# Optimization experiments

Hardware: AMD Instinct MI355X
Metric: run time of the kernel (lower is better)

## Reference

```python
"""Hybrid bidirectional encoder trunk (Hymba-style parallel head groups).

Each layer: x + W_out( concat[ diff_attention_branch * silu(g_a), spatial_gating_branch * silu(g_g) ] )
where all branch inputs come from ONE combined input projection of RMSNorm(x).
A final RMSNorm is applied after DEPTH layers. The same parameters are applied to two
request batches.

Inputs:  x_prompt (BATCH, SEQ, D_MODEL), x_sample (DEC_BATCH, DEC_SEQ, D_MODEL), weights.
Outputs: (y_prompt (BATCH, SEQ, D_MODEL), y_sample (DEC_BATCH, DEC_SEQ, D_MODEL)).
"""
import math
import jax, jax.numpy as jnp
from jax import lax
import numpy as np

D_MODEL = 1024
BATCH = 8
SEQ = 4096
DEPTH = 4
DEC_BATCH = 16
DEC_SEQ = 4096

D_ATT = D_MODEL // 2
N_ATT_HEADS = 4
ATT_HEAD_DIM = D_ATT // N_ATT_HEADS
QK_DIM = ATT_HEAD_DIM // 2
D_GMLP = D_MODEL - D_ATT
N_GMLP_GROUPS = 4
GMLP_GROUP_DIM = D_GMLP // N_GMLP_GROUPS
CHUNK = 128
Q_BLOCK = 128
EPS = 1e-6
D_IN = 4 * D_ATT + 3 * D_GMLP
SPLITS = (D_ATT, 2 * D_ATT, 3 * D_ATT, 4 * D_ATT,
          4 * D_ATT + D_GMLP, 4 * D_ATT + 2 * D_GMLP)


def rmsnorm(x, g):
    xf = x.astype(jnp.float32)
    ms = jnp.mean(xf * xf, axis=-1, keepdims=True)
    return (xf * lax.rsqrt(ms + EPS) * g.astype(jnp.float32)).astype(x.dtype)


def alibi_slopes(n):
    return jnp.asarray(np.array([2.0 ** (-8.0 * (i + 1) / n) for i in range(n)], dtype=np.float32))


def lambda_init_fn(layer_idx):
    return 0.8 - 0.6 * math.exp(-0.3 * layer_idx)


def diff_attention(q, k, v, lam, lam_init, sub_g):
    B, S = q.shape[0], q.shape[1]
    nblk = S // Q_BLOCK
    scale = QK_DIM ** -0.5
    slopes = alibi_slopes(N_ATT_HEADS)
    pos = jnp.arange(S)
    qb = q.reshape(B, nblk, Q_BLOCK, N_ATT_HEADS, 2, QK_DIM).transpose(1, 0, 2, 3, 4, 5)

    def one_block(args):
        q_blk, blk = args
        t = blk * Q_BLOCK + jnp.arange(Q_BLOCK)
        dist = jnp.abs(t[:, None] - pos[None, :]).astype(jnp.float32)
        bias = -slopes[:, None, None] * dist
        s = jnp.einsum('bqhcd,bshcd->bhcqs', q_blk, k).astype(jnp.float32) * scale
        p = jax.nn.softmax(s + bias[None, :, None], axis=-1)
        a = p[:, :, 0] - lam * p[:, :, 1]
        return jnp.einsum('bhqs,bshe->bqhe', a.astype(v.dtype), v)

    o = lax.map(one_block, (qb, jnp.arange(nblk)))
    o = o.transpose(1, 0, 2, 3, 4).reshape(B, S, N_ATT_HEADS, ATT_HEAD_DIM)
    o = rmsnorm(o, sub_g) * (1.0 - lam_init)
    return o.reshape(B, S, D_ATT)


def spatial_gating(u, vg, vnorm_g, w_s, b_s):
    B, S = u.shape[0], u.shape[1]
    nc = S // CHUNK
    vn = rmsnorm(vg, vnorm_g).reshape(B, nc, CHUNK, N_GMLP_GROUPS, GMLP_GROUP_DIM)
    sv = jnp.einsum('gts,bcsgd->bctgd', w_s, vn) + b_s.T[None, None, :, :, None]
    return u * sv.reshape(B, S, D_GMLP)


def hybrid_layer(x, l, norm_g, w_in, lambda_qk, subln_g, vnorm_g, w_s, b_s, w_out):
    B, S = x.shape[0], x.shape[1]
    h = rmsnorm(x, norm_g[l])
    z = jnp.einsum('bsd,de->bse', h, w_in[l])
    zq, zk, zv, g_att, u, vg, g_gm = jnp.split(z, SPLITS, axis=-1)
    q = zq.reshape(B, S, N_ATT_HEADS, 2, QK_DIM)
    k = zk.reshape(B, S, N_ATT_HEADS, 2, QK_DIM)
    v = zv.reshape(B, S, N_ATT_HEADS, ATT_HEAD_DIM)
    lam_init = lambda_init_fn(l)
    lq = lambda_qk[l].astype(jnp.float32)
    lam = jnp.exp(jnp.sum(lq[0] * lq[1])) - jnp.exp(jnp.sum(lq[2] * lq[3])) + lam_init
    att = diff_attention(q, k, v, lam, lam_init, subln_g[l]) * jax.nn.silu(g_att)
    sgu = spatial_gating(u, vg, vnorm_g[l], w_s[l], b_s[l]) * jax.nn.silu(g_gm)
    y = jnp.einsum('bse,ed->bsd', jnp.concatenate([att, sgu], axis=-1), w_out[l])
    return x + y


def trunk(x, norm_g, w_in, lambda_qk, subln_g, vnorm_g, w_s, b_s, w_out, final_g):
    for l in range(DEPTH):
        x = hybrid_layer(x, l, norm_g, w_in, lambda_qk, subln_g, vnorm_g, w_s, b_s, w_out)
    return rmsnorm(x, final_g)


def setup_inputs(seed: int = 0) -> dict:
    key = jax.random.key(seed)
    ks = jax.random.split(key, 12)
    f32 = jnp.float32
    x_prompt = jax.random.normal(ks[0], (BATCH, SEQ, D_MODEL), f32)
    x_sample = jax.random.normal(ks[1], (DEC_BATCH, DEC_SEQ, D_MODEL), f32)
    norm_g = 1.0 + 0.02 * jax.random.normal(ks[2], (DEPTH, D_MODEL), f32)
    w_in = jax.random.normal(ks[3], (DEPTH, D_MODEL, D_IN), f32) * D_MODEL ** -0.5
    lambda_qk = 0.1 * jax.random.normal(ks[4], (DEPTH, 4, QK_DIM), f32)
    subln_g = 1.0 + 0.02 * jax.random.normal(ks[5], (DEPTH, ATT_HEAD_DIM), f32)
    vnorm_g = 1.0 + 0.02 * jax.random.normal(ks[6], (DEPTH, D_GMLP), f32)
    w_s = jax.random.normal(ks[7], (DEPTH, N_GMLP_GROUPS, CHUNK, CHUNK), f32) * CHUNK ** -0.5
    b_s = 1.0 + 0.1 * jax.random.normal(ks[8], (DEPTH, N_GMLP_GROUPS, CHUNK), f32)
    w_out = jax.random.normal(ks[9], (DEPTH, D_MODEL, D_MODEL), f32) * D_MODEL ** -0.5
    final_g = 1.0 + 0.02 * jax.random.normal(ks[10], (D_MODEL,), f32)
    return {"x_prompt": x_prompt, "x_sample": x_sample, "norm_g": norm_g, "w_in": w_in,
            "lambda_qk": lambda_qk, "subln_g": subln_g, "vnorm_g": vnorm_g, "w_s": w_s,
            "b_s": b_s, "w_out": w_out, "final_g": final_g}


def reference(x_prompt, x_sample, norm_g, w_in, lambda_qk, subln_g, vnorm_g, w_s, b_s, w_out, final_g):
    y_prompt = trunk(x_prompt, norm_g, w_in, lambda_qk, subln_g, vnorm_g, w_s, b_s, w_out, final_g)
    y_sample = trunk(x_sample, norm_g, w_in, lambda_qk, subln_g, vnorm_g, w_s, b_s, w_out, final_g)
    return (y_prompt, y_sample)
```

## Files before the change

### kernel.hip

```cpp
#include <hip/hip_runtime.h>
#include <hip/hip_bf16.h>
#include <hip/hip_cooperative_groups.h>
#include <cstdio>
#include <cstdint>
#include <cmath>
namespace cg = cooperative_groups;
__device__ __forceinline__ int lane_now() { unsigned z; asm volatile("s_mov_b32 %0, 0" : "=s"(z)); return (int)__builtin_amdgcn_mbcnt_hi(~0u, __builtin_amdgcn_mbcnt_lo(~0u, z)); }
namespace pg8 {
#define PG8_LAS __attribute__((address_space(3)))
typedef unsigned short bf16_t;
typedef short bf16x8 __attribute__((ext_vector_type(8)));
typedef float f32x4 __attribute__((ext_vector_type(4)));
typedef unsigned u32x4 __attribute__((ext_vector_type(4)));
constexpr int BM = 256, BK = 64, HALF = 128, HTB = HALF * BK * 2  , STAGE_BYTES = 8 * HTB, NXCD = 8, WGM = 8;

__host__ __device__ __forceinline__ int lds_byte(int r, int c) { const int st = (r >> 4) * 2 + (c >> 5), rr = r & 15, cc = c & 31, ob = rr * 64 + cc * 2; return st * 1024 + (ob ^ (((ob >> 9) & 1) << 5)); }
__host__ __device__ __forceinline__ void stage_rc(int b, int& R, int& C) { const int st = b / 1024, sb = b % 1024, swz = sb ^ (((sb >> 9) & 1) << 5); R = (st >> 1) * 16 + swz / 64; C = (st & 1) * 32 + (swz % 64) / 2; }
__host__ __device__ __forceinline__ int perm32(int rho) { const int n = rho >> 4, i = rho & 15; return 8 * (i >> 2) + 4 * n + (i & 3); }

struct Unit { int pm, pn; };
struct Gemm { const bf16_t* A; const bf16_t* Bt; int M, N, K, lda, kjump; };

struct StaticOrder {
    int nM, nN, nwg, G, c;
// ... 145 lines not shown
            PG8_LDB(B0, 0, 0); PG8_SCHED; PG8_LDA(At, 0, 0); PG8_STAGE(PG8_SA(1, 1), a1 + hstepA, voffA);
            PG8_WAIT_L(8); PG8_BAR; PG8_WAIT_L(0); PG8_MMA(0, 0, At, B0); PG8_BAR; PG8_SCHED;
            PG8_LDB(B1, 0, 1); PG8_STAGE(PG8_SB(0, 0), b2, voffB);
            PG8_BAR; PG8_WAIT_L(0); PG8_MMA(0, 1, At, B1); PG8_BAR;
            PG8_LDA(At, 0, 1); PG8_STAGE(PG8_SA(0, 0), a2, voffA);
            PG8_BAR; PG8_WAIT_L(0); PG8_MMA(1, 0, At, B0); PG8_BAR; PG8_SCHED;
            PG8_STAGE(PG8_SB(0, 1), b2 + hstepB, voffB);
            PG8_WAIT_V(6); PG8_BAR; PG8_MMA(1, 1, At, B1); PG8_BAR;
            PG8_LDB(B0, 1, 0); PG8_SCHED; PG8_LDA(At, 1, 0); PG8_STAGE(PG8_SA(0, 1), a2 + hstepA, voffA);
            PG8_WAIT_L(8); PG8_BAR; PG8_WAIT_L(0); PG8_MMA(0, 0, At, B0); PG8_BAR; PG8_SCHED;
            PG8_LDB(B1, 1, 1); PG8_STAGE(PG8_SB(1, 0), b3, voffB);
            PG8_BAR; PG8_WAIT_L(0); PG8_MMA(0, 1, At, B1); PG8_BAR;
            PG8_LDA(At, 1, 1); PG8_STAGE(PG8_SA(1, 0), a3, voffA);
            PG8_BAR; PG8_WAIT_L(0); PG8_MMA(1, 0, At, B0); PG8_BAR; PG8_SCHED;
            PG8_STAGE(PG8_SB(1, 1), b3 + hstepB, voffB);
            PG8_WAIT_V(6); PG8_BAR; PG8_MMA(1, 1, At, B1); PG8_BAR;
            }
        }
        if constexpr (ALIGN_EPI) { if (wr == 0) PG8_BAR; }
        if constexpr (!Epi::AFTER_DRAIN) { E(acc, cur, wr, wc, fr, fq); S.done(cur); }
        if (!has_next) break;
#pragma unroll
        for (int a = 0; a < 2; ++a)
#pragma unroll
            for (int b = 0; b < 2; ++b)
#pragma unroll
                for (int m = 0; m < 4; ++m)
#pragma unroll
                    for (int n = 0; n < 2; ++n) acc[a][b][m][n] = (f32x4){0.f, 0.f, 0.f, 0.f};
        cur = nxt; cA = nA; cB = nB; ++ui;
        if constexpr (ALIGN_EPI) { if (wr == 1) PG8_BAR; }
    }
    PG8_WAIT_V(0);
    if constexpr (!ALIGN_EPI) { if (wr == 0) PG8_BAR; }
    PG8_BAR;
    if constexpr (Epi::AFTER_DRAIN) { E.fused(acc, cur, wr, wc, fr, fq, lds, wid, lane); S.done(cur); }
#undef PG8_KOFFA
#undef PG8_SA
#undef PG8_SB
#undef PG8_STAGE
#undef PG8_LDA
#undef PG8_LDB
#undef PG8_MMA
#undef PG8_WAIT_V
#undef PG8_WAIT_L
#undef PG8_BAR
#undef PG8_SCHED
}
}
namespace mix {
#define LAS __attribute__((address_space(3)))
typedef unsigned short bf16_t;
typedef short bf16x8 __attribute__((ext_vector_type(8)));
typedef short s16x4 __attribute__((ext_vector_type(4)));
typedef short v4i16_t __attribute__((ext_vector_type(4)));
typedef float f32x16 __attribute__((ext_vector_type(16)));
typedef float f32x4 __attribute__((ext_vector_type(4)));
typedef unsigned u32x4 __attribute__((ext_vector_type(4)));
typedef unsigned u32x2 __attribute__((ext_vector_type(2)));
typedef float f32x2_t __attribute__((ext_vector_type(2))); typedef __bf16 bf16x2_t __attribute__((ext_vector_type(2)));
constexpr int ZP = 3584, SEQ = 4096;
constexpr int KBUF = 32768;
constexpr int EXP = 132;
constexpr int QF_OFF = 98304;
constexpr int WSF_OFF = 131072;
constexpr float LOG2E = 1.4426950408889634f;
__device__ __forceinline__ int crow(int r, int hi) { return (r & 3) + 8 * (r >> 2) + 4 * hi; }
__device__ __forceinline__ unsigned cvtpk(float lo, float hi) { f32x2_t v = {lo, hi}; bf16x2_t b = __builtin_convertvector(v, bf16x2_t); return __builtin_bit_cast(unsigned, b); }
__device__ __forceinline__ float bf2f(unsigned short b) { return __uint_as_float((unsigned)b << 16); }
__device__ __forceinline__ float bflo(unsigned w) { return __uint_as_float(w << 16); }
__device__ __forceinline__ float bfhi(unsigned w) { return __uint_as_float(w & 0xffff0000u); }
__device__ __forceinline__ s16x4 vtr(const LAS unsigned char* p) { return __builtin_bit_cast(s16x4, __builtin_amdgcn_ds_read_tr16_b64_v4i16((LAS v4i16_t*)p)); }
__device__ __forceinline__ float swap32(float v) { auto rr = __builtin_amdgcn_permlane32_swap(__float_as_uint(v), __float_as_uint(v), false, false); return (__builtin_amdgcn_mbcnt_lo(~0u, 0u) & 32) ? __uint_as_float(rr[0]) : __uint_as_float(rr[1]); }
__device__ __forceinline__ float silu(float x) { return x * __builtin_amdgcn_rcpf(1.0f + __builtin_amdgcn_exp2f(-x * LOG2E)); }
__device__ __forceinline__ unsigned vtr_off(int lane, int cc, int t) {
    const int hi = lane >> 5, blk = (lane >> 4) & 1, q4 = (lane & 15) >> 2, p = lane & 3;
    return 256u * (4 * hi + 8 * t + q4) + 16u * (((cc ^ q4) << 2) | ((2 * blk + (p >> 1)) ^ (hi + 2 * t))) + 8u * (p & 1);
}
__device__ __forceinline__ void glds16(const void* gsrc, unsigned lds_dst) { unsigned keep;
    asm volatile("s_mov_b32 %0, m0\n\ts_mov_b32 m0, %2\n\ts_nop 0\n\tglobal_load_lds_dwordx4 %1, off\n\ts_mov_b32 m0, %0" : "=&s"(keep) : "v"(gsrc), "s"(lds_dst) : "memory"); }
__device__ __forceinline__ unsigned vst_off(int row, int ch) { return 256u * row + 16u * (ch ^ (((row & 3) << 2) | ((row >> 2) & 3))); }

__device__ __forceinline__ int att_tile(int i, int d0, int nl) { const int j = i - 2; const int tl = d0 - 1 - j, tr = d0 + i - nl; int t = (j < nl) ? tl : tr; t = (i < 2) ? d0 + i : t; return t; }
__device__ __forceinline__ void attn_unit(LAS unsigned char* lds, bf16_t* Z, int b, int h, int qb, float slope2, float lam, float oml, const float* subg, const int wave_in, const int W, const bool first, const bool has_next, const int bN, const int hN, const int qbN, bool dry = false) {
    int tid_ = wave_in * 64 + lane_now(); asm volatile("" : "+v"(tid_));
    const int tid = tid_, lane = tid & 63, r32 = lane & 31, hi = lane >> 5; const int wid = __builtin_amdgcn_readfirstlane(tid >> 6);
    const int c = wid >> 2, qs = wid & 3;
    const size_t rowbase = (size_t)b * SEQ;
    LAS unsigned char* qlds = lds + QF_OFF + wid * 4096 + lane * 16;
    { const bf16_t* Qw = Z + (rowbase + qb * 128 + qs * 32 + r32) * ZP + h * 128 + c * 64 + hi * 8;
      bf16x8 qt[4];
#pragma unroll
      for (int s = 0; s < 4; ++s) qt[s] = *(const bf16x8*)(Qw + s * 16);
      asm volatile("" : "+v"(qt[0]), "+v"(qt[1]), "+v"(qt[2]), "+v"(qt[3]));
#pragma unroll
      for (int s = 0; s < 4; ++s) *(LAS bf16x8*)(qlds + s * 1024) = qt[s]; }
    const int vrow0 = 8 * wid + (lane >> 4), vrow1 = vrow0 + 4;
    const bf16_t* vg0 = Z + (rowbase + vrow0) * ZP + 1024 + h * 128 + ((lane & 15) ^ (((vrow0 & 3) << 2) | ((vrow0 >> 2) & 3))) * 8;
    const bf16_t* vg1 = Z + (rowbase + vrow1) * ZP + 1024 + h * 128 + ((lane & 15) ^ (((vrow1 & 3) << 2) | ((vrow1 >> 2) & 3))) * 8;
    const bf16_t* kg0 = vg0 - 512; const bf16_t* kg1 = vg1 - 512;
    unsigned kaddr[4], vaddr[4][2];
#pragma unroll
    for (int s = 0; s < 4; ++s) kaddr[s] = vst_off(r32, c * 8 + 2 * s + hi);
#pragma unroll
    for (int cc = 0; cc < 4; ++cc) { vaddr[cc][0] = 49152u + vtr_off(lane, cc, 0); vaddr[cc][1] = 49152u + vtr_off(lane, cc, 1); }
    LAS float* wsf = (LAS float*)(lds + WSF_OFF) + wid * 64;
    const unsigned lds0 = (unsigned)(uintptr_t)lds;
    const int q0w = qb * 128 + qs * 32, qpos = q0w + r32;
    bf16x8 kaug[2];
    { u32x4 w; w.y = hi ? 0x00003F80u : 0u; w.z = 0u; w.w = 0u;
      const unsigned k0b = __float_as_uint((float)r32) >> 16, k1b = __float_as_uint((float)(32 + r32)) >> 16;
      w.x = hi ? 0x3F803F80u : (k0b | (k0b << 16)); kaug[0] = __builtin_bit_cast(bf16x8, w);
      w.x = hi ? 0x3F803F80u : (k1b | (k1b << 16)); kaug[1] = __builtin_bit_cast(bf16x8, w); }
    unsigned slw;
    { const unsigned sh = cvtpk(slope2, 0.f) & 0xffffu; const float shf = __uint_as_float(sh << 16); const unsigned sl = cvtpk(slope2 - shf, 0.f) & 0xffffu; slw = sh | (sl << 16); }
    bf16x8 ones; { u32x4 w; w.x = w.y = w.z = w.w = 0x3F803F80u; ones = __builtin_bit_cast(bf16x8, w); }
    f32x16 ol = f32x16{};
    const int d0 = 2 * qb;
    float mhat = 0.f; f32x16 o[4]; const f32x16 zero16 = f32x16{};
#pragma unroll
    for (int cc = 0; cc < 4; ++cc) o[cc] = f32x16{};
    const int nl = (d0 < W) ? d0 : W, nr = (62 - d0 < W) ? 62 - d0 : W, NT = 2 + nl + nr;
#define ATT_TILE(i) att_tile((i), d0, nl)
#define ATT_DMAK_(k0p, k1p, tile, slot) do { const size_t go = (size_t)(tile) * 64 * ZP; const unsigned bb = lds0 + (slot) * 16384 + wid * 2048; \
        glds16((k0p) + go, (unsigned)__builtin_amdgcn_readfirstlane(bb)); glds16((k1p) + go, (unsigned)__builtin_amdgcn_readfirstlane(bb + 1024)); } while (0)
#define ATT_DMAK(tile, slot) ATT_DMAK_(kg0, kg1, tile, slot)
#define ATT_DMAV_(v0p, v1p, tile, slot) do { const size_t go = (size_t)(tile) * 64 * ZP; const unsigned bb = lds0 + 49152 + (slot) * 16384 + wid * 2048; \
        glds16((v0p) + go, (unsigned)__builtin_amdgcn_readfirstlane(bb)); glds16((v1p) + go, (unsigned)__builtin_amdgcn_readfirstlane(bb + 1024)); } while (0)
#define ATT_DMAV(tile, slot) ATT_DMAV_(vg0, vg1, tile, slot)
#define ATT_BAR() do { asm volatile("s_waitcnt vmcnt(0)" ::: "memory"); __syncthreads(); } while (0)
#define ATT_BAR4() do { asm volatile("s_waitcnt vmcnt(4)" ::: "memory"); __syncthreads(); } while (0)
#define MX3(a, b, c) __builtin_fmaxf(__builtin_fmaxf((a), (b)), (c))
#define ATT_QAUG(dst, kvs) do { const float sg_ = ((kvs) <= q0w) ? 1.0f : -1.0f; const float x_ = __builtin_fmaf(sg_ * slope2, (float)((tile_) * 64 - qpos), -mhat); \
        const unsigned wa_ = cvtpk(x_, x_); const float r1_ = x_ - __uint_as_float(wa_ & 0xffff0000u); const unsigned wb_ = cvtpk(r1_, r1_); const float r2_ = r1_ - __uint_as_float(wb_ & 0xffff0000u); \
        const unsigned wc_ = cvtpk(r2_, 0.f); u32x4 w_; w_.x = hi ? ((wa_ & 0xffffu) | (wb_ & 0xffff0000u)) : (((kvs) <= q0w) ? slw : (slw ^ 0x80008000u)); w_.y = hi ? wc_ : 0u; w_.z = 0u; w_.w = 0u; dst = __builtin_bit_cast(bf16x8, w_); } while (0)
#define ATT_QK(tile, kslot) do { const int tile_ = (tile); const LAS unsigned char* kb_ = lds + (kslot) * 16384; bf16x8 kf_[8]; \
        _Pragma("unroll") for (int s = 0; s < 4; ++s) { kf_[2 * s] = *(const LAS bf16x8*)(kb_ + kaddr[s]); kf_[2 * s + 1] = *(const LAS bf16x8*)(kb_ + kaddr[s] + 8192); } \
        bf16x8 qf[4]; _Pragma("unroll") for (int s = 0; s < 4; ++s) qf[s] = *(const LAS bf16x8*)(qlds + s * 1024); \
        bf16x8 qa0_, qa1_; ATT_QAUG(qa0_, tile_ * 64); ATT_QAUG(qa1_, tile_ * 64 + 32); \
        s0 = __builtin_amdgcn_mfma_f32_32x32x16_bf16(kaug[0], qa0_, zero16, 0, 0, 0); s1 = __builtin_amdgcn_mfma_f32_32x32x16_bf16(kaug[1], qa1_, zero16, 0, 0, 0); \
        _Pragma("unroll") for (int s = 0; s < 4; ++s) { s0 = __builtin_amdgcn_mfma_f32_32x32x16_bf16(kf_[2 * s], qf[s], s0, 0, 0, 0); s1 = __builtin_amdgcn_mfma_f32_32x32x16_bf16(kf_[2 * s + 1], qf[s], s1, 0, 0, 0); } \
        if (tile_ == d0 + (qs >> 1)) { const float m2_ = -2.0f * slope2; \
            if (qs & 1) { _Pragma("unroll") for (int r = 0; r < 16; ++r) s1[r] = __builtin_fmaf(m2_, __builtin_fmaxf((float)(crow(r, hi) - r32), 0.f), s1[r]); } \
            else { _Pragma("unroll") for (int r = 0; r < 16; ++r) s0[r] = __builtin_fmaf(m2_, __builtin_fmaxf((float)(crow(r, hi) - r32), 0.f), s0[r]); } } } while (0)
#define ATT_ROWMAX(rm) do { float a_ = MX3(s0[0], s0[1], s1[0]), b_ = MX3(s0[2], s0[3], s1[1]); a_ = MX3(a_, s1[2], s1[3]); \
        _Pragma("unroll") for (int r = 4; r < 16; r += 4) { a_ = MX3(a_, s0[r], s0[r + 1]); b_ = MX3(b_, s0[r + 2], s0[r + 3]); a_ = MX3(a_, s1[r], s1[r + 1]); b_ = MX3(b_, s1[r + 2], s1[r + 3]); } \
        rm = __builtin_fmaxf(a_, b_); rm = __builtin_fmaxf(rm, swap32(rm)); } while (0)
#define ATT_RESC_CHECK(rm) do { if (__any(rm > 8.0f)) { const float dl = __builtin_fmaxf(rm, 0.f); mhat += dl; \
        _Pragma("unroll") for (int r = 0; r < 16; ++r) { s0[r] -= dl; s1[r] -= dl; } \
        const float f = __builtin_amdgcn_exp2f(-dl); wsf[r32] = f; resc = true; } } while (0)
#define ATT_EXP_PACK() do { \
        _Pragma("unroll") for (int r = 0; r < 16; ++r) { s0[r] = __builtin_amdgcn_exp2f(s0[r]); s1[r] = __builtin_amdgcn_exp2f(s1[r]); } \
        u32x4 w; \
        w.x = cvtpk(s0[0], s0[1]); w.y = cvtpk(s0[2], s0[3]); w.z = cvtpk(s0[4], s0[5]); w.w = cvtpk(s0[6], s0[7]); pf[0] = __builtin_bit_cast(bf16x8, w); \
        w.x = cvtpk(s0[8], s0[9]); w.y = cvtpk(s0[10], s0[11]); w.z = cvtpk(s0[12], s0[13]); w.w = cvtpk(s0[14], s0[15]); pf[1] = __builtin_bit_cast(bf16x8, w); \
        w.x = cvtpk(s1[0], s1[1]); w.y = cvtpk(s1[2], s1[3]); w.z = cvtpk(s1[4], s1[5]); w.w = cvtpk(s1[6], s1[7]); pf[2] = __builtin_bit_cast(bf16x8, w); \
        w.x = cvtpk(s1[8], s1[9]); w.y = cvtpk(s1[10], s1[11]); w.z = cvtpk(s1[12], s1[13]); w.w = cvtpk(s1[14], s1[15]); pf[3] = __builtin_bit_cast(bf16x8, w); } while (0)
#define ATT_RESC_APPLY() do { if (resc) { asm volatile("s_waitcnt lgkmcnt(0)" ::: "memory"); __builtin_amdgcn_wave_barrier(); \
        _Pragma("unroll") for (int k = 0; k < 4; ++k) { const f32x4 fv_ = *(const LAS f32x4*)(wsf + 8 * k + 4 * hi); \
            _Pragma("unroll") for (int cc = 0; cc < 4; ++cc) { o[cc][4 * k + 0] *= fv_[0]; o[cc][4 * k + 1] *= fv_[1]; o[cc][4 * k + 2] *= fv_[2]; o[cc][4 * k + 3] *= fv_[3]; } \
            ol[4 * k + 0] *= fv_[0]; ol[4 * k + 1] *= fv_[1]; ol[4 * k + 2] *= fv_[2]; ol[4 * k + 3] *= fv_[3]; } \
        asm volatile("s_waitcnt lgkmcnt(0)" ::: "memory"); __builtin_amdgcn_wave_barrier(); } } while (0)
#define ATT_VRD(dst, vb_, cc) do { _Pragma("unroll") for (int ks = 0; ks < 4; ++ks) { dst[2 * ks] = vtr(vb_ + vaddr[cc][0] + ks * 4096); dst[2 * ks + 1] = vtr(vb_ + vaddr[cc][1] + ks * 4096); } } while (0)
#define ATT_VF(src, ks) (bf16x8){src[2 * (ks)][0], src[2 * (ks)][1], src[2 * (ks)][2], src[2 * (ks)][3], src[2 * (ks) + 1][0], src[2 * (ks) + 1][1], src[2 * (ks) + 1][2], src[2 * (ks) + 1][3]}
#define ATT_PV(cc, src) do { _Pragma("unroll") for (int ks = 0; ks < 4; ++ks) o[cc] = __builtin_amdgcn_mfma_f32_32x32x16_bf16(pf[ks], ATT_VF(src, ks), o[cc], 0, 0, 0); } while (0)
    f32x16 s0, s1; bf16x8 pf[4]; bool resc = false;
    if (c == 0) __builtin_amdgcn_s_setprio(1);
    {
        if (first) { ATT_DMAK(ATT_TILE(0), 0); ATT_DMAV(ATT_TILE(0), 0); ATT_DMAK(ATT_TILE(1), 1); }
        { const int i2 = (2 < NT) ? 2 : NT - 1; const int t2 = ATT_TILE(i2); ATT_DMAK(t2, 2); ATT_DMAV(ATT_TILE(1), 1); } }
    ATT_BAR4();
    { ATT_QK(ATT_TILE(0), 0); float rm; ATT_ROWMAX(rm); ATT_RESC_CHECK(rm); ATT_EXP_PACK(); resc = false; }
    ATT_BAR();
#define ATT_PVC(cc, src) do { _Pragma("unroll") for (int ks = 0; ks < 4; ++ks) o[cc] = __builtin_amdgcn_mfma_f32_32x32x16_bf16(pc[ks], ATT_VF(src, ks), o[cc], 0, 0, 0); } while (0)
#define ATT_LSUM() do { _Pragma("unroll") for (int ks = 0; ks < 4; ++ks) ol = __builtin_amdgcn_mfma_f32_32x32x16_bf16(pc[ks], ones, ol, 0, 0, 0); } while (0)
    int m3 = 0;
    for (int i = 0; i < NT - 1; ++i) {
        const int m3p1 = (m3 == 2) ? 0 : m3 + 1, m3p2 = (m3 == 0) ? 2 : m3 - 1;
        { const int i3 = __builtin_elementwise_min(i + 3, NT - 1); const int t3 = ATT_TILE(i3); ATT_DMAK(t3, m3); }
        { const int i2 = __builtin_elementwise_min(i + 2, NT - 1); const int t2 = ATT_TILE(i2); ATT_DMAV(t2, m3p2); }
        const int t1 = ATT_TILE(i + 1);
        const LAS unsigned char* vb = lds + m3 * 16384;
        s16x4 va[8], vbb[8];
        bf16x8 pc[4];
#pragma unroll
        for (int k = 0; k < 4; ++k) pc[k] = pf[k];
        ATT_VRD(va, vb, 0);
        ATT_QK(t1, m3p1);
        ATT_VRD(vbb, vb, 1);
        float rm; ATT_ROWMAX(rm); ATT_RESC_CHECK(rm);
        ATT_PVC(0, va);
        ATT_VRD(va, vb, 2);
        ATT_PVC(1, vbb);
        ATT_VRD(vbb, vb, 3);
        ATT_EXP_PACK();
        ATT_PVC(2, va);
        ATT_LSUM();
        ATT_PVC(3, vbb);
        asm volatile("" : "+v"(pf[0]), "+v"(pf[1]), "+v"(pf[2]), "+v"(pf[3]));
#pragma unroll
        for (int g_ = 0; g_ < 20; ++g_) { __builtin_amdgcn_sched_group_barrier(0x008, 1, 0); __builtin_amdgcn_sched_group_barrier(0x002, 3, 0); __builtin_amdgcn_sched_group_barrier(0x100, 1, 0); }
        ATT_RESC_APPLY(); resc = false;
        ATT_BAR4();
        m3 = m3p1;
    }
    {
        const LAS unsigned char* vb = lds + m3 * 16384;
        s16x4 va[8], vbb[8]; bf16x8 pc[4];
#pragma unroll
        for (int k = 0; k < 4; ++k) pc[k] = pf[k];
        ATT_VRD(va, vb, 0); ATT_VRD(vbb, vb, 1); ATT_PVC(0, va); ATT_VRD(va, vb, 2); ATT_PVC(1, vbb); ATT_VRD(vbb, vb, 3); ATT_PVC(2, va); ATT_LSUM(); ATT_PVC(3, vbb);
        ATT_BAR();
    }
    __builtin_amdgcn_s_setprio(0);
    if (has_next) {
        const size_t rbN = (size_t)bN * SEQ; const int d0N = 2 * qbN;
        const bf16_t* vgN0 = Z + (rbN + vrow0) * ZP + 1024 + hN * 128 + ((lane & 15) ^ (((vrow0 & 3) << 2) | ((vrow0 >> 2) & 3))) * 8;
        const bf16_t* vgN1 = Z + (rbN + vrow1) * ZP + 1024 + hN * 128 + ((lane & 15) ^ (((vrow1 & 3) << 2) | ((vrow1 >> 2) & 3))) * 8;
        ATT_DMAK_(vgN0 - 512, vgN1 - 512, d0N, 0); ATT_DMAV_(vgN0, vgN1, d0N, 0); ATT_DMAK_(vgN0 - 512, vgN1 - 512, d0N + 1, 1);
    }
#undef ATT_TILE
#undef ATT_DMAK
#undef ATT_DMAK_
#undef ATT_DMAV_
#undef ATT_BAR
#undef ATT_BAR4
#undef ATT_DMAV
#undef ATT_QK
#undef ATT_ROWMAX
#undef ATT_RESC_CHECK
#undef ATT_EXP_PACK
#undef ATT_RESC_APPLY
#undef ATT_VRD
#undef ATT_VF
#undef ATT_PV
#undef ATT_PVC
#undef ATT_LSUM
#undef ATT_QAUG
#undef MX3
    u32x2 gpre[8];
#pragma unroll
    for (int it = 0; it < 8; ++it) gpre[it] = *(const u32x2*)(Z + (rowbase + qb * 128 + wid * 16 + 2 * it + hi) * ZP + h * 128 + 4 * r32 + 1536);
    f32x4 fv[4];
    { const float lc = (c == 0) ? 1.0f : -lam;
#pragma unroll
      for (int k = 0; k < 4; ++k) { fv[k][0] = lc * __builtin_amdgcn_rcpf(ol[4 * k + 0]); fv[k][1] = lc * __builtin_amdgcn_rcpf(ol[4 * k + 1]); fv[k][2] = lc * __builtin_amdgcn_rcpf(ol[4 * k + 2]); fv[k][3] = lc * __builtin_amdgcn_rcpf(ol[4 * k + 3]); } }
    LAS float* Ex = (LAS float*)(lds + 65536);
    if (c == 1) {
#pragma unroll
        for (int cc = 0; cc < 4; ++cc)
#pragma unroll
            for (int r = 0; r < 16; ++r) Ex[(qs * 32 + crow(r, hi)) * EXP + cc * 32 + r32] = o[cc][r] * fv[r >> 2][r & 3];
    }
    __syncthreads();
    if (c == 0) {
#pragma unroll
        for (int cc = 0; cc < 4; ++cc)
#pragma unroll
            for (int r = 0; r < 16; ++r) { LAS float* p = Ex + (qs * 32 + crow(r, hi)) * EXP + cc * 32 + r32; *p = *p + o[cc][r] * fv[r >> 2][r & 3]; }
    }
    __syncthreads();
    { const f32x4 sg = *(const f32x4*)(subg + 4 * r32);
#pragma unroll
      for (int it = 0; it < 8; ++it) { const int row = wid * 16 + 2 * it + hi;
        const f32x4 v = *(const LAS f32x4*)(Ex + row * EXP + 4 * r32);
        float ss = (v[0] * v[0] + v[1] * v[1]) + (v[2] * v[2] + v[3] * v[3]);
        ss += __shfl_xor(ss, 1); ss += __shfl_xor(ss, 2); ss += __shfl_xor(ss, 4); ss += __shfl_xor(ss, 8); ss += __shfl_xor(ss, 16);
        const float rs = __builtin_amdgcn_rsqf(ss * (1.0f / 128.0f) + 1e-6f) * oml;
        bf16_t* zr = Z + (rowbase + qb * 128 + row) * ZP + h * 128 + 4 * r32;
        const u32x2 gw = gpre[it];
        const float o0 = v[0] * rs * sg[0] * silu(bflo(gw.x)), o1 = v[1] * rs * sg[1] * silu(bfhi(gw.x)), o2 = v[2] * rs * sg[2] * silu(bflo(gw.y)), o3 = v[3] * rs * sg[3] * silu(bfhi(gw.y));
        u32x2 ow; ow.x = cvtpk(o0, o1); ow.y = cvtpk(o2, o3); if (!dry) *(u32x2*)zr = ow; } }
    __syncthreads();
}

__device__ __forceinline__ void sgu_unit(LAS unsigned char* lds, bf16_t* Z, int b, int chunk, const float* vng, const bf16_t* Wsb, const float* bs, const int wave_in, bool dry = false) {
    int tid_ = wave_in * 64 + lane_now(); asm volatile("" : "+v"(tid_));
    const int tid = tid_, lane = tid & 63, r32 = lane & 31, hi = lane >> 5; const int wid = __builtin_amdgcn_readfirstlane(tid >> 6);
    const size_t rowbase = (size_t)b * SEQ + (size_t)chunk * 128;
    { f32x4 g0 = *(const f32x4*)(vng + lane * 8), g1 = *(const f32x4*)(vng + lane * 8 + 4);
#pragma unroll 8
      for (int it = 0; it < 16; ++it) { const int row = wid * 16 + it;
        const u32x4 raw = *(const u32x4*)(Z + (rowbase + row) * ZP + 2560 + lane * 8);
        float x[8] = {bflo(raw.x), bfhi(raw.x), bflo(raw.y), bfhi(raw.y), bflo(raw.z), bfhi(raw.z), bflo(raw.w), bfhi(raw.w)};
        float ss = 0.f;
#pragma unroll
        for (int j = 0; j < 8; ++j) ss += x[j] * x[j];
#pragma unroll
        for (int of = 1; of < 64; of <<= 1) ss += __shfl_xor(ss, of);
        const float rs = __builtin_amdgcn_rsqf(ss * (1.0f / 512.0f) + 1e-6f);
        u32x4 w; w.x = cvtpk(x[0] * rs * g0[0], x[1] * rs * g0[1]); w.y = cvtpk(x[2] * rs * g0[2], x[3] * rs * g0[3]); w.z = cvtpk(x[4] * rs * g1[0], x[5] * rs * g1[1]); w.w = cvtpk(x[6] * rs * g1[2], x[7] * rs * g1[3]);
        *(LAS u32x4*)(lds + (lane >> 4) * 32768 + vst_off(row, lane & 15)) = w; } }
    __syncthreads();
    const int tb = wid & 3, dh = wid >> 2;
    unsigned va[2][2];
#pragma unroll
    for (int c2 = 0; c2 < 2; ++c2) { va[c2][0] = vtr_off(lane, dh * 2 + c2, 0); va[c2][1] = vtr_off(lane, dh * 2 + c2, 1); }
    for (int g = 0; g < 4; ++g) {
        bf16x8 af[8];
        { const bf16_t* wp = Wsb + ((size_t)(g * 128 + tb * 32 + r32)) * 128 + 4 * hi;
#pragma unroll
          for (int ks = 0; ks < 8; ++ks) { const u32x2 lo = *(const u32x2*)(wp + 16 * ks), hh = *(const u32x2*)(wp + 16 * ks + 8); u32x4 w; w.x = lo.x; w.y = lo.y; w.z = hh.x; w.w = hh.y; af[ks] = __builtin_bit_cast(bf16x8, w); } }
        f32x16 acc[2]; acc[0] = f32x16{}; acc[1] = f32x16{};
        const LAS unsigned char* tbp = lds + g * 32768;
#pragma unroll
        for (int c2 = 0; c2 < 2; ++c2)
#pragma unroll
            for (int ks = 0; ks < 8; ++ks) { const s16x4 lo = vtr(tbp + va[c2][0] + ks * 4096), hh = vtr(tbp + va[c2][1] + ks * 4096);
                const bf16x8 vf = (bf16x8){lo[0], lo[1], lo[2], lo[3], hh[0], hh[1], hh[2], hh[3]};
                acc[c2] = __builtin_amdgcn_mfma_f32_32x32x16_bf16(af[ks], vf, acc[c2], 0, 0, 0); }
        unsigned short uu_[2][16], gg_[2][16];
// ... 58 lines not shown

struct Args { const float* xp; const float* xs; const float* norm_g; const float* w_in; const float* lambda_qk; const float* subln_g; const float* vnorm_g;
              const float* w_s; const float* b_s; const float* w_out; const float* final_g; float* out; unsigned char* ws; };

__global__ void __launch_bounds__(NTHREADS) hymba_fwd(Args a) {
    extern __shared__ __attribute__((aligned(16))) unsigned char lds_raw[];
    LAS unsigned char* lds = (LAS unsigned char*)lds_raw;
    cg::grid_group grid = cg::this_grid();
    const int tid = threadIdx.x, lane = tid & 63; const int wave = __builtin_amdgcn_readfirstlane(tid >> 6);
    const int G = gridDim.x, bx = blockIdx.x;
    const int vcu = (G % 8 == 0) ? (bx % 8) * (G / 8) + bx / 8 : bx;
    unsigned char* ws = a.ws;
    float* misc = (float*)(ws + WS_MISC);
    unsigned* hmax = (unsigned*)(ws + WS_HMAX);
    bf16* WinT = (bf16*)(ws + WS_WIN); bf16* WoutT = (bf16*)(ws + WS_WOUT); bf16* Wsb = (bf16*)(ws + WS_WS);
    unsigned long long* ssq = (unsigned long long*)(ws + WS_SSQ);
    bf16* XB = (bf16*)(ws + WS_XB); bf16* Z = (bf16*)(ws + WS_Z);

    {
        const int gw = vcu * NWAVES + wave, NGW = G * NWAVES;
        LAS float* scr = (LAS float*)(lds + wave * 16384);
        constexpr int I_IN = (DM / 64) * (DIN / 32), I_OUT = (DM / 64) * (DM / 32), I_L = I_IN + I_OUT;
        for (int it = gw; it < DEPTH * I_L; it += NGW) { const int l = it / I_L; int r = it % I_L;
            if (r < I_IN) transpose_item(a.w_in + (size_t)l * DM * DIN, DM, DIN, WinT + (size_t)l * DIN * DM, a.norm_g + l * DM, scr, r, lane);
            else transpose_item(a.w_out + (size_t)l * DM * DM, DM, DM, WoutT + (size_t)l * DM * DM, nullptr, scr, r - I_IN, lane); }
        for (int i = (bx * NTHREADS + tid); i < DEPTH * 4 * 128 * 128 / 2; i += G * NTHREADS) { const float2 v = ((const float2*)a.w_s)[i]; ((unsigned*)Wsb)[i] = pk2(v.x, v.y); }
        for (int i = (bx * NTHREADS + tid); i < 4 * M; i += G * NTHREADS) ssq[M + i] = 0ull;
        for (int i = (bx * NTHREADS + tid); i < DEPTH * NB * 32; i += G * NTHREADS) hmax[i] = 0u;
        for (int m0 = gw; m0 < M; m0 += 4 * NGW) {
            f32x4 v[4][4];
#pragma unroll
            for (int q = 0; q < 4; ++q) { const int m = m0 + q * NGW; if (m < M) { const float* xr = (m < M_P) ? a.xp + (size_t)m * DM : a.xs + (size_t)(m - M_P) * DM; const f32x4* x4 = (const f32x4*)xr + lane;
#pragma unroll
                for (int j = 0; j < 4; ++j) v[q][j] = x4[64 * j]; } }
#pragma unroll
            for (int q = 0; q < 4; ++q) { const int m = m0 + q * NGW; if (m < M) { float s = 0.f;
#pragma unroll
                for (int j = 0; j < 4; ++j) s += (v[q][j].x * v[q][j].x + v[q][j].y * v[q][j].y) + (v[q][j].z * v[q][j].z + v[q][j].w * v[q][j].w);
                s = wave_sum(s);
                if (lane == 0) ssq[m] = (unsigned long long)(s * pg8::SSQ_SCALE);
                unsigned long long* o8 = (unsigned long long*)(XB + (size_t)m * DM) + lane;
#pragma unroll
                for (int j = 0; j < 4; ++j) o8[64 * j] = (unsigned long long)pk2(v[q][j].x, v[q][j].y) | ((unsigned long long)pk2(v[q][j].z, v[q][j].w) << 32); } }
        }
        if (bx == 0 && wave == 0) {
            for (int l = 0; l < DEPTH; ++l) { const float* lq = a.lambda_qk + l * 256;
                const float s1 = wave_sum(lq[lane] * lq[64 + lane]), s2 = wave_sum(lq[128 + lane] * lq[192 + lane]);
                const float li = 0.8f - 0.6f * expf(-0.3f * (float)l);
                if (lane == 0) { misc[2 * l] = expf(s1) - expf(s2) + li; misc[2 * l + 1] = li; } }
        }
    }
    grid.sync();

    for (int l = 0; l < DEPTH; ++l) {
        {
            pg8::Gemm g{XB, WinT + (size_t)l * DIN * DM, M, DIN, DM, DM, 0}; pg8::StaticOrder S; S.init(M, DIN, G, bx);
            pg8::EpiZ E{Z, ssq + (size_t)l * M, 0.125f * 1.4426950408889634f, hmax + l * NB * 32};
#ifndef NO_GEMM1
            pg8::gemm_phase<pg8::EpiZ, pg8::StaticOrder, true, true>(lds, g, S, E, wave);
#endif
#ifdef PROBE_GEMM1X2
            grid.sync();
#ifdef PROBE_SYNC2
        grid.sync(); grid.sync(); grid.sync(); grid.sync();
#endif
            pg8::gemm_phase<pg8::EpiZ, pg8::StaticOrder, true, true>(lds, g, S, E, wave);
#endif
        }
        grid.sync();
#ifdef PROBE_SYNC2
        grid.sync(); grid.sync(); grid.sync(); grid.sync();
#endif
        {
            const float lam = __uint_as_float(__builtin_amdgcn_readfirstlane(__float_as_uint(misc[2 * l]))), li = __uint_as_float(__builtin_amdgcn_readfirstlane(__float_as_uint(misc[2 * l + 1])));
            const unsigned* hmaxL = hmax + l * NB * 32;
            const int nper = G / 8, xcd = vcu / nper, slot = vcu % nper;
#ifndef NO_ATT
            const int nunits = (G == 256) ? 12 : (NB * 4 * 32 - bx + G - 1) / G;
            for (int i = 0; i < nunits; ++i) { int pair, qb, pairN, qbN;
                if (G == 256) { pair = i * 8 + ((xcd + i) & 7); qb = (slot + 11 * i) & 31; pairN = (i + 1) * 8 + ((xcd + i + 1) & 7); qbN = (slot + 11 * (i + 1)) & 31; }
                else { const int u = bx + i * G; pair = u >> 5; qb = u & 31; pairN = (u + G) >> 5; qbN = (u + G) & 31; }
                const int b = pair >> 2, h = pair & 3;
                const float slope2 = exp2f(-2.0f * (float)(h + 1)) * 1.4426950408889634f;
                int W;
                { const unsigned* hp = hmaxL + b * 32 + h * 4; float R2 = 0.f;
                  for (int c = 0; c < 2; ++c) { const float q2 = __uint_as_float(__builtin_amdgcn_readfirstlane(hp[2 * c])) + __uint_as_float(__builtin_amdgcn_readfirstlane(hp[2 * c + 1]));
                      const float k2 = __uint_as_float(__builtin_amdgcn_readfirstlane(hp[16 + 2 * c])) + __uint_as_float(__builtin_amdgcn_readfirstlane(hp[16 + 2 * c + 1])); R2 = fmaxf(R2, q2 * k2); }
                  const float R = sqrtf(R2) * 1.02f + 0.5f; const float dd = (160.0f + 2.0f * R) / slope2;
                  const float wf = floorf((dd - 1.0f) * (1.0f / 64.0f)) + 1.0f; W = (wf >= 62.0f) ? 62 : (wf < 0.f ? 0 : (int)wf); }
                mix::attn_unit(lds, Z, b, h, qb, slope2, lam, 1.0f - li, a.subln_g + l * 128, wave, W, i == 0, i + 1 < nunits, pairN >> 2, pairN & 3, qbN); }
#endif
#ifndef NO_SGU
#ifdef PROBE_SGU2
            for (int u = bx; u < NB * 32; u += G)
                mix::sgu_unit(lds, Z, u >> 5, u & 31, a.vnorm_g + l * 512, Wsb + (size_t)l * 4 * 128 * 128, a.b_s + l * 512, wave, true);
#endif
            for (int u = bx; u < NB * 32; u += G)
                mix::sgu_unit(lds, Z, u >> 5, u & 31, a.vnorm_g + l * 512, Wsb + (size_t)l * 4 * 128 * 128, a.b_s + l * 512, wave);
#endif
        }
        grid.sync();
#ifdef PROBE_SYNC2
        grid.sync(); grid.sync(); grid.sync(); grid.sync();
#endif
        {
            pg8::Gemm g{Z, WoutT + (size_t)l * DM * DM, M, DM, DM, DIN, 3072}; pg8::StaticOrder S; S.init(M, DM, G, bx);
            pg8::EpiRes E{XB, ssq + (size_t)(l + 1) * M, false};
#ifdef PROBE_GEMM2X2
            { pg8::EpiRes E2 = E; E2.dry = true; pg8::gemm_phase<pg8::EpiRes, pg8::StaticOrder, true, true>(lds, g, S, E2, wave); grid.sync(); }
#endif
#ifndef NO_GEMM2
            pg8::gemm_phase<pg8::EpiRes, pg8::StaticOrder, true, true>(lds, g, S, E, wave);
#endif
        }
        grid.sync();
#ifdef PROBE_SYNC2
        grid.sync(); grid.sync(); grid.sync(); grid.sync();
#endif
    }
    {
        int lane_ = lane_now(); asm volatile("" : "+v"(lane_)); const int lane = lane_;
        const int gw = vcu * NWAVES + wave, NGW = G * NWAVES;
        const f32x4* g4 = (const f32x4*)a.final_g + lane; f32x4 gv[4];
#pragma unroll
        for (int j = 0; j < 4; ++j) gv[j] = g4[64 * j];
        for (int m0 = gw; m0 < M; m0 += 4 * NGW) {
            unsigned long long w[4][4]; unsigned long long sq[4];
#pragma unroll
            for (int q = 0; q < 4; ++q) { const int m = m0 + q * NGW; if (m < M) { sq[q] = ssq[(size_t)4 * M + m]; const unsigned long long* xr = (const unsigned long long*)(XB + (size_t)m * DM) + lane;
#pragma unroll
                for (int j = 0; j < 4; ++j) w[q][j] = xr[64 * j]; } }
#pragma unroll
            for (int q = 0; q < 4; ++q) { const int m = m0 + q * NGW; if (m < M) {
                const float rs = __builtin_amdgcn_rsqf((float)sq[q] * (pg8::SSQ_INV / 1024.0f) + 1e-6f);
                f32x4* o4 = (f32x4*)(a.out + (size_t)m * DM) + lane;
#pragma unroll
                for (int j = 0; j < 4; ++j) { const unsigned lo = (unsigned)w[q][j], hi = (unsigned)(w[q][j] >> 32);
                    f32x4 v = {__uint_as_float(lo << 16), __uint_as_float(lo & 0xffff0000u), __uint_as_float(hi << 16), __uint_as_float(hi & 0xffff0000u)};
                    o4[64 * j] = v * rs * gv[j]; } } }
        }
    }
}

extern "C" void kernel_launch(void* const* d_in, const int* in_sizes, int n_in, void* d_out, int out_size, void* d_ws, size_t ws_size, hipStream_t stream) {
    static int grid = 0;
    if (grid == 0) {
        if (n_in != 11 || in_sizes[0] != M_P * DM || out_size != M * DM || ws_size < WS_END) { fprintf(stderr, "kernel_launch: unexpected shapes (n_in %d in0 %d out %d ws %zu)\n", n_in, n_in > 0 ? in_sizes[0] : -1, out_size, ws_size); grid = -1; return; }
        int dev = 0, cus = 0, per_cu = 0;
        if (hipGetDevice(&dev) != hipSuccess || hipDeviceGetAttribute(&cus, hipDeviceAttributeMultiprocessorCount, dev) != hipSuccess) { grid = -1; return; }
        if (hipFuncSetAttribute((const void*)hymba_fwd, hipFuncAttributeMaxDynamicSharedMemorySize, LDS_BYTES) != hipSuccess) { fprintf(stderr, "kernel_launch: hipFuncSetAttribute failed\n"); grid = -1; return; }
        if (hipOccupancyMaxActiveBlocksPerMultiprocessor(&per_cu, (const void*)hymba_fwd, NTHREADS, LDS_BYTES) != hipSuccess || per_cu < 1) { fprintf(stderr, "kernel_launch: occupancy query says %d blocks per CU\n", per_cu); per_cu = 1; }
        (void)hipGetLastError();
        grid = cus;
    }
    if (grid < 0) return;
    Args a{};
    a.xp = (const float*)d_in[0]; a.xs = (const float*)d_in[1]; a.norm_g = (const float*)d_in[2]; a.w_in = (const float*)d_in[3]; a.lambda_qk = (const float*)d_in[4];
    a.subln_g = (const float*)d_in[5]; a.vnorm_g = (const float*)d_in[6]; a.w_s = (const float*)d_in[7]; a.b_s = (const float*)d_in[8]; a.w_out = (const float*)d_in[9]; a.final_g = (const float*)d_in[10];
    a.out = (float*)d_out; a.ws = (unsigned char*)d_ws;
    void* args[] = {&a};
    hipError_t e = hipLaunchCooperativeKernel((const void*)hymba_fwd, dim3(grid), dim3(NTHREADS), args, LDS_BYTES, stream);
    if (e != hipSuccess) fprintf(stderr, "kernel_launch: cooperative launch failed: %s (grid %d)\n", hipGetErrorString(e), grid);
}
```

Baseline: 9.876 ms.

## Skip online-softmax max tracking when score bound is small; trim off-diagonal QK

Computes a per-unit bound on q·k magnitude and, when it is small enough, skips the row-max and rescale check in attention, relying on the ALiBi-augmented fixed max offset. It also peels the first iteration and uses a cheaper QK macro for off-diagonal tiles that shares one augmentation vector and drops the diagonal-mask fix-up. The scheduling barrier pattern is adjusted to match the reduced instruction count. This relies on the bound being conservative. The shared augmentation vector assumes both halves of a tile fall on the same side of the query position.

```diff
diff --git a/kernel.hip b/kernel.hip
--- a/kernel.hip
+++ b/kernel.hip
@@ -251,7 +251,7 @@
 __device__ __forceinline__ unsigned vst_off(int row, int ch) { return 256u * row + 16u * (ch ^ (((row & 3) << 2) | ((row >> 2) & 3))); }
 
 __device__ __forceinline__ int att_tile(int i, int d0, int nl) { const int j = i - 2; const int tl = d0 - 1 - j, tr = d0 + i - nl; int t = (j < nl) ? tl : tr; t = (i < 2) ? d0 + i : t; return t; }
-__device__ __forceinline__ void attn_unit(LAS unsigned char* lds, bf16_t* Z, int b, int h, int qb, float slope2, float lam, float oml, const float* subg, const int wave_in, const int W, const bool first, const bool has_next, const int bN, const int hN, const int qbN, bool dry = false) {
+__device__ __forceinline__ void attn_unit(LAS unsigned char* lds, bf16_t* Z, int b, int h, int qb, float slope2, float lam, float oml, const float* subg, const int wave_in, const int W, const bool track, const bool first, const bool has_next, const int bN, const int hN, const int qbN, bool dry = false) {
     int tid_ = wave_in * 64 + lane_now(); asm volatile("" : "+v"(tid_));
     const int tid = tid_, lane = tid & 63, r32 = lane & 31, hi = lane >> 5; const int wid = __builtin_amdgcn_readfirstlane(tid >> 6);
     const int c = wid >> 2, qs = wid & 3;
@@ -312,6 +312,12 @@
         if (tile_ == d0 + (qs >> 1)) { const float m2_ = -2.0f * slope2; \
             if (qs & 1) { _Pragma("unroll") for (int r = 0; r < 16; ++r) s1[r] = __builtin_fmaf(m2_, __builtin_fmaxf((float)(crow(r, hi) - r32), 0.f), s1[r]); } \
             else { _Pragma("unroll") for (int r = 0; r < 16; ++r) s0[r] = __builtin_fmaf(m2_, __builtin_fmaxf((float)(crow(r, hi) - r32), 0.f), s0[r]); } } } while (0)
+#define ATT_QK_OFF(tile, kslot) do { const int tile_ = (tile); const LAS unsigned char* kb_ = lds + (kslot) * 16384; bf16x8 kf_[8]; \
+        _Pragma("unroll") for (int s = 0; s < 4; ++s) { kf_[2 * s] = *(const LAS bf16x8*)(kb_ + kaddr[s]); kf_[2 * s + 1] = *(const LAS bf16x8*)(kb_ + kaddr[s] + 8192); } \
+        bf16x8 qf[4]; _Pragma("unroll") for (int s = 0; s < 4; ++s) qf[s] = *(const LAS bf16x8*)(qlds + s * 1024); \
+        bf16x8 qa0_; ATT_QAUG(qa0_, tile_ * 64); \
+        s0 = __builtin_amdgcn_mfma_f32_32x32x16_bf16(kaug[0], qa0_, zero16, 0, 0, 0); s1 = __builtin_amdgcn_mfma_f32_32x32x16_bf16(kaug[1], qa0_, zero16, 0, 0, 0); \
+        _Pragma("unroll") for (int s = 0; s < 4; ++s) { s0 = __builtin_amdgcn_mfma_f32_32x32x16_bf16(kf_[2 * s], qf[s], s0, 0, 0, 0); s1 = __builtin_amdgcn_mfma_f32_32x32x16_bf16(kf_[2 * s + 1], qf[s], s1, 0, 0, 0); } } while (0)
 #define ATT_ROWMAX(rm) do { float a_ = MX3(s0[0], s0[1], s1[0]), b_ = MX3(s0[2], s0[3], s1[1]); a_ = MX3(a_, s1[2], s1[3]); \
         _Pragma("unroll") for (int r = 4; r < 16; r += 4) { a_ = MX3(a_, s0[r], s0[r + 1]); b_ = MX3(b_, s0[r + 2], s0[r + 3]); a_ = MX3(a_, s1[r], s1[r + 1]); b_ = MX3(b_, s1[r + 2], s1[r + 3]); } \
         rm = __builtin_fmaxf(a_, b_); rm = __builtin_fmaxf(rm, swap32(rm)); } while (0)
@@ -339,12 +345,13 @@
         if (first) { ATT_DMAK(ATT_TILE(0), 0); ATT_DMAV(ATT_TILE(0), 0); ATT_DMAK(ATT_TILE(1), 1); }
         { const int i2 = (2 < NT) ? 2 : NT - 1; const int t2 = ATT_TILE(i2); ATT_DMAK(t2, 2); ATT_DMAV(ATT_TILE(1), 1); } }
     ATT_BAR4();
-    { ATT_QK(ATT_TILE(0), 0); float rm; ATT_ROWMAX(rm); ATT_RESC_CHECK(rm); ATT_EXP_PACK(); resc = false; }
+    { ATT_QK(ATT_TILE(0), 0); if (track) { float rm; ATT_ROWMAX(rm); ATT_RESC_CHECK(rm); } ATT_EXP_PACK(); resc = false; }
     ATT_BAR();
 #define ATT_PVC(cc, src) do { _Pragma("unroll") for (int ks = 0; ks < 4; ++ks) o[cc] = __builtin_amdgcn_mfma_f32_32x32x16_bf16(pc[ks], ATT_VF(src, ks), o[cc], 0, 0, 0); } while (0)
 #define ATT_LSUM() do { _Pragma("unroll") for (int ks = 0; ks < 4; ++ks) ol = __builtin_amdgcn_mfma_f32_32x32x16_bf16(pc[ks], ones, ol, 0, 0, 0); } while (0)
     int m3 = 0;
-    for (int i = 0; i < NT - 1; ++i) {
+    {
+        const int i = 0;
         const int m3p1 = (m3 == 2) ? 0 : m3 + 1, m3p2 = (m3 == 0) ? 2 : m3 - 1;
         { const int i3 = __builtin_elementwise_min(i + 3, NT - 1); const int t3 = ATT_TILE(i3); ATT_DMAK(t3, m3); }
         { const int i2 = __builtin_elementwise_min(i + 2, NT - 1); const int t2 = ATT_TILE(i2); ATT_DMAV(t2, m3p2); }
@@ -357,7 +364,7 @@
         ATT_VRD(va, vb, 0);
         ATT_QK(t1, m3p1);
         ATT_VRD(vbb, vb, 1);
-        float rm; ATT_ROWMAX(rm); ATT_RESC_CHECK(rm);
+        if (track) { float rm; ATT_ROWMAX(rm); ATT_RESC_CHECK(rm); }
         ATT_PVC(0, va);
         ATT_VRD(va, vb, 2);
         ATT_PVC(1, vbb);
@@ -368,7 +375,38 @@
         ATT_PVC(3, vbb);
         asm volatile("" : "+v"(pf[0]), "+v"(pf[1]), "+v"(pf[2]), "+v"(pf[3]));
 #pragma unroll
-        for (int g_ = 0; g_ < 20; ++g_) { __builtin_amdgcn_sched_group_barrier(0x008, 1, 0); __builtin_amdgcn_sched_group_barrier(0x002, 3, 0); __builtin_amdgcn_sched_group_barrier(0x100, 1, 0); }
+        for (int g_ = 0; g_ < 16; ++g_) { __builtin_amdgcn_sched_group_barrier(0x008, 1, 0); __builtin_amdgcn_sched_group_barrier(0x002, 3, 0); __builtin_amdgcn_sched_group_barrier(0x100, 1, 0); }
+        __builtin_amdgcn_sched_group_barrier(0x008, 4, 0);
+        ATT_RESC_APPLY(); resc = false;
+        ATT_BAR4();
+        m3 = m3p1;
+    }
+    for (int i = 1; i < NT - 1; ++i) {
+        const int m3p1 = (m3 == 2) ? 0 : m3 + 1, m3p2 = (m3 == 0) ? 2 : m3 - 1;
+        { const int i3 = __builtin_elementwise_min(i + 3, NT - 1); const int t3 = ATT_TILE(i3); ATT_DMAK(t3, m3); }
+        { const int i2 = __builtin_elementwise_min(i + 2, NT - 1); const int t2 = ATT_TILE(i2); ATT_DMAV(t2, m3p2); }
+        const int t1 = ATT_TILE(i + 1);
+        const LAS unsigned char* vb = lds + m3 * 16384;
+        s16x4 va[8], vbb[8];
+        bf16x8 pc[4];
+#pragma unroll
+        for (int k = 0; k < 4; ++k) pc[k] = pf[k];
+        ATT_VRD(va, vb, 0);
+        ATT_QK_OFF(t1, m3p1);
+        ATT_VRD(vbb, vb, 1);
+        if (track) { float rm; ATT_ROWMAX(rm); ATT_RESC_CHECK(rm); }
+        ATT_PVC(0, va);
+        ATT_VRD(va, vb, 2);
+        ATT_PVC(1, vbb);
+        ATT_VRD(vbb, vb, 3);
+        ATT_EXP_PACK();
+        ATT_PVC(2, va);
+        ATT_LSUM();
+        ATT_PVC(3, vbb);
+        asm volatile("" : "+v"(pf[0]), "+v"(pf[1]), "+v"(pf[2]), "+v"(pf[3]));
+#pragma unroll
+        for (int g_ = 0; g_ < 16; ++g_) { __builtin_amdgcn_sched_group_barrier(0x008, 1, 0); __builtin_amdgcn_sched_group_barrier(0x002, 3, 0); __builtin_amdgcn_sched_group_barrier(0x100, 1, 0); }
+        __builtin_amdgcn_sched_group_barrier(0x008, 4, 0);
         ATT_RESC_APPLY(); resc = false;
         ATT_BAR4();
         m3 = m3p1;
@@ -396,6 +434,7 @@
 #undef ATT_BAR4
 #undef ATT_DMAV
 #undef ATT_QK
+#undef ATT_QK_OFF
 #undef ATT_ROWMAX
 #undef ATT_RESC_CHECK
 #undef ATT_EXP_PACK
@@ -620,13 +659,14 @@
                 else { const int u = bx + i * G; pair = u >> 5; qb = u & 31; pairN = (u + G) >> 5; qbN = (u + G) & 31; }
                 const int b = pair >> 2, h = pair & 3;
                 const float slope2 = exp2f(-2.0f * (float)(h + 1)) * 1.4426950408889634f;
-                int W;
+                int W; float Rg;
                 { const unsigned* hp = hmaxL + b * 32 + h * 4; float R2 = 0.f;
                   for (int c = 0; c < 2; ++c) { const float q2 = __uint_as_float(__builtin_amdgcn_readfirstlane(hp[2 * c])) + __uint_as_float(__builtin_amdgcn_readfirstlane(hp[2 * c + 1]));
                       const float k2 = __uint_as_float(__builtin_amdgcn_readfirstlane(hp[16 + 2 * c])) + __uint_as_float(__builtin_amdgcn_readfirstlane(hp[16 + 2 * c + 1])); R2 = fmaxf(R2, q2 * k2); }
-                  const float R = sqrtf(R2) * 1.02f + 0.5f; const float dd = (160.0f + 2.0f * R) / slope2;
+                  const float R = sqrtf(R2) * 1.02f + 0.5f; Rg = R; const float dd = (160.0f + 2.0f * R) / slope2;
                   const float wf = floorf((dd - 1.0f) * (1.0f / 64.0f)) + 1.0f; W = (wf >= 62.0f) ? 62 : (wf < 0.f ? 0 : (int)wf); }
-                mix::attn_unit(lds, Z, b, h, qb, slope2, lam, 1.0f - li, a.subln_g + l * 128, wave, W, i == 0, i + 1 < nunits, pairN >> 2, pairN & 3, qbN); }
+                const bool track = !(Rg <= 48.0f);
+                mix::attn_unit(lds, Z, b, h, qb, slope2, lam, 1.0f - li, a.subln_g + l * 128, wave, W, track, i == 0, i + 1 < nunits, pairN >> 2, pairN & 3, qbN); }
 #endif
 #ifndef NO_SGU
 #ifdef PROBE_SGU2
```

New measurement: 9.748 ms. About the same (-1.3%).
